# Optimization experiments

Measured on AMD Instinct MI355X. Metric: run time of the kernel, lower is better.

Reference implementation:

```python
import functools
import jax, jax.numpy as jnp
from jax import lax

D_MODEL = 2048
BATCH = 4
SEQ = 2048
DEPTH = 1
DEC_BATCH = 32
DEC_SEQ = 1
PAST_LEN = 16384

MIX_WIDTH = D_MODEL
ATTN_WIDTH = MIX_WIDTH // 2
GMLP_WIDTH = MIX_WIDTH - ATTN_WIDTH
HEAD_DIM = 64
N_HEADS = ATTN_WIDTH // HEAD_DIM
N_KV_HEADS = 4
GQA_GROUP = N_HEADS // N_KV_HEADS
KV_WIDTH = N_KV_HEADS * HEAD_DIM
WINDOW = 128
ROPE_THETA = 500000.0
ROPE_DIM = HEAD_DIM // 4
CHUNK = 128
GMLP_GROUP_DIM = 128
N_GMLP_GROUPS = GMLP_WIDTH // GMLP_GROUP_DIM
D_FF = ((8 * D_MODEL // 3 + 127) // 128) * 128
N_SUB = 3
ALPHA = (2.0 * DEPTH) ** 0.25
BETA = (8.0 * DEPTH) ** -0.25
LN_EPS = 1e-5
Q_END = ATTN_WIDTH
K_END = Q_END + KV_WIDTH
V_END = K_END + KV_WIDTH
U_END = V_END + GMLP_WIDTH
IN_WIDTH = U_END + GMLP_WIDTH


def layer_norm(x, g, b):
    xf = x.astype(jnp.float32)
    mu = xf.mean(-1, keepdims=True)
    var = jnp.square(xf - mu).mean(-1, keepdims=True)
    return ((xf - mu) * lax.rsqrt(var + LN_EPS) * g + b).astype(x.dtype)


def rms_norm(x, g):
    xf = x.astype(jnp.float32)
    return (xf * lax.rsqrt(jnp.square(xf).mean(-1, keepdims=True) + LN_EPS) * g).astype(x.dtype)


def partial_rope(x, pos):
    half = ROPE_DIM // 2
    inv = ROPE_THETA ** (-(jnp.arange(half, dtype=jnp.float32) * 2.0) / ROPE_DIM)
    ang = pos.astype(jnp.float32)[:, None] * inv[None, :]
    cos = jnp.cos(ang)[None, :, None, :]
    sin = jnp.sin(ang)[None, :, None, :]
    xr = x[..., :ROPE_DIM].astype(jnp.float32)
    x1, x2 = xr[..., :half], xr[..., half:]
    rot = jnp.concatenate([x1 * cos - x2 * sin, x2 * cos + x1 * sin], -1).astype(x.dtype)
    return jnp.concatenate([rot, x[..., ROPE_DIM:]], -1)


def sink_attention(q, k, v, mask, sinks):
    s = jnp.einsum('...qkgd,...ckd->...kgqc', q.astype(jnp.float32), k.astype(jnp.float32)) * (HEAD_DIM ** -0.5)
    s = jnp.where(mask, s, -jnp.inf)
    sink = sinks.astype(jnp.float32).reshape(N_KV_HEADS, GQA_GROUP, 1, 1)
    m = jnp.maximum(s.max(-1, keepdims=True), sink)
    p = jnp.exp(s - m)
    w = p / (p.sum(-1, keepdims=True) + jnp.exp(sink - m))
    return jnp.einsum('...kgqc,...ckd->...qkgd', w.astype(v.dtype), v)


def spatial_mix(vn, w_s, b_s):
    t = vn.shape[-3]
    w = jnp.where(jnp.tril(jnp.ones((t, t), dtype=bool)), w_s[:, :t, :t], 0.0).astype(vn.dtype)
    mix = jnp.einsum('gij,...jgd->...igd', w, vn)
    return mix + b_s[:, :t].T[:, :, None].astype(vn.dtype)


def gmlp_branch(pu, pv, gn_g, gn_b, w_s, b_s):
    u = jax.nn.gelu(pu)
    v = jax.nn.gelu(pv)
    grp = v.shape[:-1] + (N_GMLP_GROUPS, GMLP_GROUP_DIM)
    vn = layer_norm(v.reshape(grp), gn_g.reshape(N_GMLP_GROUPS, GMLP_GROUP_DIM), gn_b.reshape(N_GMLP_GROUPS, GMLP_GROUP_DIM))
    gated = u.reshape(grp) * spatial_mix(vn, w_s, b_s)
    return gated.reshape(u.shape), vn.reshape(v.shape)


def split_projection(p):
    return p[..., :Q_END], p[..., Q_END:K_END], p[..., K_END:V_END], p[..., V_END:U_END], p[..., U_END:IN_WIDTH]


def mix_output(attn, gm, out_g, w_o):
    merged = jnp.concatenate([rms_norm(attn, out_g[:ATTN_WIDTH]), rms_norm(gm, out_g[ATTN_WIDTH:])], -1)
    return merged @ w_o


def mixer_prompt(h, w_in, sinks, gn_g, gn_b, w_s, b_s, out_g, w_o):
    b, s, _ = h.shape
    q, k, v, pu, pv = split_projection(h @ w_in)
    pos = jnp.arange(s)
    q = partial_rope(q.reshape(b, s, N_HEADS, HEAD_DIM), pos)
    k = partial_rope(k.reshape(b, s, N_KV_HEADS, HEAD_DIM), pos)
    v = v.reshape(b, s, N_KV_HEADS, HEAD_DIM)
    nb = s // WINDOW
    qb = q.reshape(b, nb, WINDOW, N_KV_HEADS, GQA_GROUP, HEAD_DIM)

    def band_keys(t):
        prev = jnp.concatenate([jnp.zeros_like(t[:, :WINDOW]), t[:, :-WINDOW]], 1)
        return jnp.concatenate([prev.reshape(b, nb, WINDOW, N_KV_HEADS, HEAD_DIM),
                                t.reshape(b, nb, WINDOW, N_KV_HEADS, HEAD_DIM)], 2)

    kb, vb = band_keys(k), band_keys(v)
    qi = jnp.arange(WINDOW)[:, None]
    ci = jnp.arange(2 * WINDOW)[None, :]
    rel = WINDOW + qi - ci
    band = (rel >= 0) & (rel < WINDOW)
    valid = band[None] & ((jnp.arange(nb)[:, None, None] > 0) | (ci >= WINDOW)[None])
    attn = sink_attention(qb, kb, vb, valid[:, None, None], sinks).reshape(b, s, ATTN_WIDTH)
    nc = s // CHUNK
    gm, _ = gmlp_branch(pu.reshape(b, nc, CHUNK, GMLP_WIDTH), pv.reshape(b, nc, CHUNK, GMLP_WIDTH), gn_g, gn_b, w_s, b_s)
    gm = gm.reshape(b, s, GMLP_WIDTH)
    buf = min(WINDOW, s)
    return mix_output(attn, gm, out_g, w_o), (k[:, s - buf:], v[:, s - buf:])


def mixer_sample(h, cache_k, cache_v, w_in, sinks, gn_g, gn_b, w_s, b_s, out_g, w_o):
    b, t, _ = h.shape
    buf = cache_k.shape[1]
    q, k, v, pu, pv = split_projection(h @ w_in)
    pos = PAST_LEN + jnp.arange(t)
    q = partial_rope(q.reshape(b, t, N_HEADS, HEAD_DIM), pos)
    k = partial_rope(k.reshape(b, t, N_KV_HEADS, HEAD_DIM), pos)
    v = v.reshape(b, t, N_KV_HEADS, HEAD_DIM)
    k_all = jnp.concatenate([cache_k.astype(k.dtype), k], 1)
    v_all = jnp.concatenate([cache_v.astype(v.dtype), v], 1)
    kpos = PAST_LEN - buf + jnp.arange(buf + t)
    rel = pos[:, None] - kpos[None, :]
    mask = (rel >= 0) & (rel < WINDOW)
    attn = sink_attention(q.reshape(b, t, N_KV_HEADS, GQA_GROUP, HEAD_DIM), k_all, v_all, mask[None, None], sinks)
    attn = attn.reshape(b, t, ATTN_WIDTH)
    gm, vn = gmlp_branch(pu, pv, gn_g, gn_b, w_s, b_s)
    return mix_output(attn, gm, out_g, w_o), (k_all[:, t:], v_all[:, t:], vn)


def swiglu(h, w_up, w_down):
    up = h @ w_up
    return (jax.nn.silu(up[..., D_FF:]) * up[..., :D_FF]) @ w_down


def run_layer(x, c, mixer, w_ada, b_ada, ln_g, ln_b, w_up, w_down):
    mod = (jax.nn.silu(c) @ w_ada + b_ada).reshape(c.shape[0], N_SUB, 3, D_MODEL)
    shift, scale, gate = mod[:, :, 0, None], mod[:, :, 1, None], mod[:, :, 2, None]

    def modulate(t, i):
        return t * (1.0 + scale[:, i]) + shift[:, i]

    x = layer_norm(ALPHA * x + 0.5 * gate[:, 0] * swiglu(modulate(x, 0), w_up[0], w_down[0]), ln_g[0], ln_b[0])
    mixed, states = mixer(modulate(x, 1))
    x = layer_norm(ALPHA * x + gate[:, 1] * mixed, ln_g[1], ln_b[1])
    x = layer_norm(ALPHA * x + 0.5 * gate[:, 2] * swiglu(modulate(x, 2), w_up[1], w_down[1]), ln_g[2], ln_b[2])
    return x, states


def setup_inputs(seed: int = 0) -> dict:
    key = jax.random.key(seed)
    ks = jax.random.split(key, 22)
    buf = min(WINDOW, PAST_LEN)

    def nrm(k, shape, scale=1.0):
        return scale * jax.random.normal(k, shape, jnp.float32)

    return {
        "x_prompt": nrm(ks[0], (BATCH, SEQ, D_MODEL)),
        "x_sample": nrm(ks[1], (DEC_BATCH, DEC_SEQ, D_MODEL)),
        "cache_k_win": nrm(ks[2], (DEPTH, DEC_BATCH, buf, N_KV_HEADS, HEAD_DIM)),
        "cache_v_win": nrm(ks[3], (DEPTH, DEC_BATCH, buf, N_KV_HEADS, HEAD_DIM)),
        "c_prompt": nrm(ks[4], (BATCH, D_MODEL)),
        "c_sample": nrm(ks[5], (DEC_BATCH, D_MODEL)),
        "w_ada": nrm(ks[6], (DEPTH, D_MODEL, N_SUB * 3 * D_MODEL), 0.5 * D_MODEL ** -0.5),
        "b_ada": nrm(ks[7], (DEPTH, N_SUB * 3 * D_MODEL), 0.02),
        "ln_g": 1.0 + nrm(ks[8], (DEPTH, N_SUB, D_MODEL), 0.02),
        "ln_b": nrm(ks[9], (DEPTH, N_SUB, D_MODEL), 0.02),
        "w_ffn_up": nrm(ks[10], (DEPTH, 2, D_MODEL, 2 * D_FF), D_MODEL ** -0.5),
        "w_ffn_down": nrm(ks[11], (DEPTH, 2, D_FF, D_MODEL), BETA * D_FF ** -0.5),
        "w_in": nrm(ks[12], (DEPTH, D_MODEL, IN_WIDTH), D_MODEL ** -0.5),
        "attn_sinks": nrm(ks[13], (DEPTH, N_HEADS), 0.5),
        "gmlp_norm_g": 1.0 + nrm(ks[14], (DEPTH, GMLP_WIDTH), 0.02),
        "gmlp_norm_b": nrm(ks[15], (DEPTH, GMLP_WIDTH), 0.02),
        "w_spatial": nrm(ks[16], (DEPTH, N_GMLP_GROUPS, CHUNK, CHUNK), CHUNK ** -0.5),
        "b_spatial": 1.0 + nrm(ks[17], (DEPTH, N_GMLP_GROUPS, CHUNK), 0.02),
        "out_norm_g": 1.0 + nrm(ks[18], (DEPTH, MIX_WIDTH), 0.02),
        "w_o": nrm(ks[19], (DEPTH, MIX_WIDTH, D_MODEL), BETA * MIX_WIDTH ** -0.5),
    }


def reference(x_prompt, x_sample, cache_k_win, cache_v_win, c_prompt, c_sample, w_ada, b_ada, ln_g, ln_b,
              w_ffn_up, w_ffn_down, w_in, attn_sinks, gmlp_norm_g, gmlp_norm_b, w_spatial, b_spatial,
              out_norm_g, w_o):
    yp, ys = x_prompt, x_sample
    kp, vp, kss, vss, gvs = [], [], [], [], []
    for l in range(DEPTH):
        mix_w = (w_in[l], attn_sinks[l], gmlp_norm_g[l], gmlp_norm_b[l], w_spatial[l], b_spatial[l], out_norm_g[l], w_o[l])
        common = (w_ada[l], b_ada[l], ln_g[l], ln_b[l], w_ffn_up[l], w_ffn_down[l])
        yp, (k_new, v_new) = run_layer(yp, c_prompt, functools.partial(mixer_prompt, w_in=mix_w[0], sinks=mix_w[1], gn_g=mix_w[2], gn_b=mix_w[3], w_s=mix_w[4], b_s=mix_w[5], out_g=mix_w[6], w_o=mix_w[7]), *common)
        ys, (k_s, v_s, gv_s) = run_layer(ys, c_sample, functools.partial(mixer_sample, cache_k=cache_k_win[l], cache_v=cache_v_win[l], w_in=mix_w[0], sinks=mix_w[1], gn_g=mix_w[2], gn_b=mix_w[3], w_s=mix_w[4], b_s=mix_w[5], out_g=mix_w[6], w_o=mix_w[7]), *common)
        kp.append(k_new)
        vp.append(v_new)
        kss.append(k_s)
        vss.append(v_s)
        gvs.append(gv_s)
    return (yp, ys, jnp.stack(kp), jnp.stack(vp), jnp.stack(kss), jnp.stack(vss), jnp.stack(gvs))
```

## Files before the change

### kernel.hip

```cpp
#include <hip/hip_runtime.h>
#include <hip/hip_cooperative_groups.h>
#include <cstdio>
#include <cstdint>
namespace cg = cooperative_groups;
#ifndef DUP_P0
#define DUP_P0 0
#endif
#ifndef DUP_UP
#define DUP_UP 0
#endif
#ifndef DUP_DN
#define DUP_DN 0
#endif
#ifndef DUP_MIX
#define DUP_MIX 0
#endif
#ifndef DUP_IN
#define DUP_IN 0
#endif
#ifndef DUP_WO
#define DUP_WO 0
#endif
#ifndef DUP_ROW
#define DUP_ROW 0
// ... 129 lines not shown
            }
        }
        if constexpr (FP8) asm volatile("s_nop 15\n\ts_nop 15\n\ts_nop 15\n\ts_nop 15" ::: "memory");
        if constexpr (ALIGN_EPI) { if (wr == 0) PG8_BAR; }
        if constexpr (!Epi::AFTER_DRAIN) { if constexpr (Epi::MIDK) E(acc, cur, wr, wc, fr, fq, ui); else E(acc, cur, wr, wc, fr, fq); S.done(cur); }
        if (!has_next) break;
#pragma unroll
        for (int a = 0; a < 2; ++a)
#pragma unroll
            for (int b = 0; b < 2; ++b)
#pragma unroll
                for (int m = 0; m < 4; ++m)
#pragma unroll
                    for (int n = 0; n < 2; ++n) acc[a][b][m][n] = (f32x4){0.f, 0.f, 0.f, 0.f};
        cur = nxt; cA = nA; cB = nB; ++ui;
        if constexpr (ALIGN_EPI) { if (wr == 1) PG8_BAR; }
    }
    PG8_WAIT_V(0);
    if constexpr (!ALIGN_EPI) { if (wr == 0) PG8_BAR; }
    PG8_BAR;
    if constexpr (Epi::AFTER_DRAIN) { E.fused(acc, cur, wr, wc, fr, fq, lds, wid, lane); S.done(cur); }
#undef PG8_SA
#undef PG8_SB
#undef PG8_STAGE
#undef PG8_LDA
#undef PG8_LDB
#undef PG8_MMA
#undef PG8_WAIT_V
#undef PG8_WAIT_L
#undef PG8_BAR
#undef PG8_SCHED
}
}
#define LAS __attribute__((address_space(3)))
typedef unsigned short bf16_t;
typedef short bf16x8 __attribute__((ext_vector_type(8)));
typedef float f32x4 __attribute__((ext_vector_type(4)));
typedef float f32x16 __attribute__((ext_vector_type(16)));
typedef unsigned u32x4 __attribute__((ext_vector_type(4)));
typedef unsigned u32x2 __attribute__((ext_vector_type(2)));

constexpr int DM = 2048, SEQ = 2048, MP = 8192, NS = 32, MT = MP + NS, MPAD = 8448;
constexpr int DFF = 5504, NUP = 2 * DFF, INW = 3584, NMOD = 18432, NC = 36;
constexpr int DFFP = 5632;
constexpr float W_UP_SCALE = 32.f, W_DN_SCALE = 64.f, ACT_SCALE = 4.f, W_O_SCALE = 64.f, MIX_SCALE = 4.f;
constexpr float ALPHA = 1.189207115002721f;
constexpr float LN_EPS = 1e-5f;
constexpr int LDS_BYTES = 147456;
constexpr size_t OFF_YP = 0, OFF_YS = 16777216, OFF_KWP = OFF_YS + 65536, OFF_VWP = OFF_KWP + 131072, OFF_KWS = OFF_VWP + 131072, OFF_VWS = OFF_KWS + 1048576, OFF_GVS = OFF_VWS + 1048576;
constexpr size_t MiB = 1u << 20;
constexpr size_t WS_CTL = 0, WS_MOD = 1 * MiB, WS_ROPE = 4 * MiB, WS_SS = 5 * MiB, WS_WUP = 8 * MiB, WS_WDN = 96 * MiB, WS_WIN = 140 * MiB, WS_WO = 154 * MiB,
                 WS_H = 162 * MiB, WS_ACT = 196 * MiB, WS_Y = 286 * MiB, WS_X1 = 352 * MiB, WS_Q = 418 * MiB, WS_U = 436 * MiB, WS_GV = 453 * MiB, WS_K = 470 * MiB, WS_V = 475 * MiB,
                 WS_MIX = 480 * MiB, WS_H8 = 514 * MiB, WS_END = 532 * MiB;
constexpr size_t WS_PART = WS_Y + 40 * MiB;
constexpr size_t WUP_ELEMS = (size_t)NUP * DM, WDN_ELEMS = (size_t)DM * DFF, WDN8_BYTES = (size_t)DM * DFFP;

struct Args { const float* in[20]; float* out; unsigned char* ws; };
typedef const Args __attribute__((address_space(4)))* KArgsPtr;

__device__ __forceinline__ unsigned pk2(float lo, float hi) { return pg8::cvt_pk_bf16(lo, hi); }
__device__ __forceinline__ float bf2f(unsigned short b) { return __builtin_bit_cast(float, (unsigned)b << 16); }
__device__ __forceinline__ float bflo(unsigned w) { return __builtin_bit_cast(float, w << 16); }
__device__ __forceinline__ float bfhi(unsigned w) { return __builtin_bit_cast(float, w & 0xffff0000u); }
__device__ __forceinline__ float wave_sum(float v) {
#pragma unroll
    for (int o = 1; o < 64; o <<= 1) v += __shfl_xor(v, o);
    return v;
}
__device__ __forceinline__ float wave_max(float v) {
#pragma unroll
    for (int o = 1; o < 64; o <<= 1) v = fmaxf(v, __shfl_xor(v, o));
    return v;
}
__device__ __forceinline__ float silu_f(float g) { return g * __builtin_amdgcn_rcpf(1.f + __expf(-g)); }
__device__ __forceinline__ float gelu_f(float x) { const float t = 1.5957691216057308f * (x + 0.044715f * x * x * x); return x * __builtin_amdgcn_rcpf(1.f + __expf(-t)); }
__device__ __forceinline__ bf16x8 pack8(float a0, float a1, float a2, float a3, float a4, float a5, float a6, float a7) {
    u32x4 w; w.x = pk2(a0, a1); w.y = pk2(a2, a3); w.z = pk2(a4, a5); w.w = pk2(a6, a7); return __builtin_bit_cast(bf16x8, w);
}
__device__ __forceinline__ unsigned pk4_fp8(float a, float b, float c, float d) { return (unsigned)__builtin_amdgcn_cvt_pk_fp8_f32(c, d, __builtin_amdgcn_cvt_pk_fp8_f32(a, b, 0, false), true); }
#define MFMA16(A, B, C) __builtin_amdgcn_mfma_f32_16x16x32_bf16((A), (B), (C), 0, 0, 0)

using pg8::Unit;
struct EpiSwiGLU {
    static constexpr bool PERM = true, AFTER_DRAIN = false, MIDK = false;
    unsigned char* O;
    __device__ __forceinline__ void operator()(const f32x4 (&acc)[2][2][4][2], const Unit& u, int wr, int wc, int fr, int fq) const {
        const int row0 = u.pm * 256 + wr * 64 + fr, col0 = u.pn * 128 + wc * 32 + 8 * fq;
        constexpr float IS = 1.f / W_UP_SCALE, OS = ACT_SCALE / W_UP_SCALE;
#pragma unroll
        for (int ai = 0; ai < 2; ++ai)
#pragma unroll
            for (int m = 0; m < 4; ++m) {
                unsigned char* rowp = O + (unsigned)(row0 + ai * 128 + m * 16) * (unsigned)DFFP + (unsigned)col0;
                const f32x4 v0 = acc[ai][0][m][0] * OS, v1 = acc[ai][0][m][1] * OS, g0 = acc[ai][1][m][0] * IS, g1 = acc[ai][1][m][1] * IS;
                u32x2 w;
                w.x = pk4_fp8(silu_f(g0[0]) * v0[0], silu_f(g0[1]) * v0[1], silu_f(g0[2]) * v0[2], silu_f(g0[3]) * v0[3]);
                w.y = pk4_fp8(silu_f(g1[0]) * v1[0], silu_f(g1[1]) * v1[1], silu_f(g1[2]) * v1[2], silu_f(g1[3]) * v1[3]);
                *(u32x2*)rowp = w;
            }
    }
};
template <bool XB  > struct EpiResid {
    static constexpr bool PERM = false, AFTER_DRAIN = false, MIDK = false;
    const void* xres; bf16_t* Y; const float* gate; float coef;
    __device__ __forceinline__ void operator()(const f32x4 (&acc)[2][2][4][2], const Unit& u, int wr, int wc, int fr, int fq) const {
        const int b = u.pm >> 3, col0 = u.pn * 256 + wc * 32 + 4 * fq, row0 = u.pm * 256 + wr * 64 + fr;
        f32x4 g4[2][2];
#pragma unroll
        for (int bj = 0; bj < 2; ++bj)
#pragma unroll
            for (int n = 0; n < 2; ++n) g4[bj][n] = *(const f32x4*)(gate + (size_t)b * NMOD + col0 + bj * 128 + n * 16) * coef;
#pragma unroll
        for (int ai = 0; ai < 2; ++ai)
#pragma unroll
            for (int m = 0; m < 4; ++m) {
                const unsigned off = (unsigned)(row0 + ai * 128 + m * 16) * (unsigned)DM + (unsigned)col0;
#pragma unroll
                for (int bj = 0; bj < 2; ++bj)
#pragma unroll
                    for (int n = 0; n < 2; ++n) {
                        f32x4 xr;
                        if (XB) { const u32x2 xw = *(const u32x2*)((const bf16_t*)xres + off + bj * 128 + n * 16); xr = (f32x4){bflo(xw.x), bfhi(xw.x), bflo(xw.y), bfhi(xw.y)}; }
                        else xr = *(const f32x4*)((const float*)xres + off + bj * 128 + n * 16);
                        const f32x4 y = xr * ALPHA + g4[bj][n] * acc[ai][bj][m][n]; u32x2 wv; wv.x = pk2(y[0], y[1]); wv.y = pk2(y[2], y[3]);
                        *(u32x2*)(Y + off + bj * 128 + n * 16) = wv;
                    }
            }
    }
};
struct EpiResidMix {
    static constexpr bool PERM = false, AFTER_DRAIN = false, MIDK = true;
    const bf16_t* xres; bf16_t* Y; const float* gate; const LAS float* rs;
    __device__ __forceinline__ void mid(f32x4 (&acc)[2][2][4][2], int ui, int wr, int fr) const {
#pragma unroll
        for (int ai = 0; ai < 2; ++ai)
#pragma unroll
            for (int m = 0; m < 4; ++m) {
                const float f = rs[((ui & 3) * 256 + ai * 128 + wr * 64 + m * 16 + fr) * 2];
#pragma unroll
                for (int bj = 0; bj < 2; ++bj)
#pragma unroll
                    for (int n = 0; n < 2; ++n) acc[ai][bj][m][n] = acc[ai][bj][m][n] * f;
            }
    }
    __device__ __forceinline__ void operator()(const f32x4 (&acc)[2][2][4][2], const Unit& u, int wr, int wc, int fr, int fq, int ui) const {
        const int b = u.pm >> 3, col0 = u.pn * 256 + wc * 32 + 4 * fq, row0 = u.pm * 256 + wr * 64 + fr;
        f32x4 g4[2][2];
#pragma unroll
        for (int bj = 0; bj < 2; ++bj)
#pragma unroll
            for (int n = 0; n < 2; ++n) g4[bj][n] = *(const f32x4*)(gate + (size_t)b * NMOD + col0 + bj * 128 + n * 16) * (1.0f / (W_O_SCALE * MIX_SCALE));
#pragma unroll
        for (int ai = 0; ai < 2; ++ai)
#pragma unroll
            for (int m = 0; m < 4; ++m) {
                const unsigned off = (unsigned)(row0 + ai * 128 + m * 16) * (unsigned)DM + (unsigned)col0;
                const float rg = rs[((ui & 3) * 256 + ai * 128 + wr * 64 + m * 16 + fr) * 2 + 1];
#pragma unroll
                for (int bj = 0; bj < 2; ++bj)
#pragma unroll
                    for (int n = 0; n < 2; ++n) {
                        const u32x2 xw = *(const u32x2*)(xres + off + bj * 128 + n * 16);
                        const f32x4 xr = (f32x4){bflo(xw.x), bfhi(xw.x), bflo(xw.y), bfhi(xw.y)};
                        const f32x4 y = xr * ALPHA + g4[bj][n] * (acc[ai][bj][m][n] * rg); u32x2 wv; wv.x = pk2(y[0], y[1]); wv.y = pk2(y[2], y[3]);
                        *(u32x2*)(Y + off + bj * 128 + n * 16) = wv;
                    }
            }
    }
};
__device__ __forceinline__ void rs_table(KArgsPtr a, LAS float* rs, const pg8::StaticOrder& S, int tid) {
    const float* SS = (const float*)(a->ws + WS_SS);
    const int rl = tid >> 1, hf = tid & 1;
    Unit u;
    for (int i = 0; i < 4 && S.next(i, u); ++i) {
        const f32x4* sp = (const f32x4*)(SS + (size_t)(u.pm * 256 + rl) * 24);
        float sum;
        if (hf == 0) { const f32x4 a0 = sp[0], a1 = sp[1], a2 = sp[2], a3 = sp[3]; sum = ((a0[0] + a0[1]) + (a0[2] + a0[3])) + ((a1[0] + a1[1]) + (a1[2] + a1[3])) + ((a2[0] + a2[1]) + (a2[2] + a2[3])) + ((a3[0] + a3[1]) + (a3[2] + a3[3])); }
        else { const f32x4 b0 = sp[4], b1 = sp[5]; sum = ((b0[0] + b0[1]) + (b0[2] + b0[3])) + ((b1[0] + b1[1]) + (b1[2] + b1[3])); }
        const float r = 1.f / sqrtf(sum * (1.f / 1024.f) + LN_EPS);
        const float other = __shfl_xor(r, 1);
        if (hf == 0) { rs[(i * 256 + rl) * 2] = r / other; rs[(i * 256 + rl) * 2 + 1] = other; }
    }
    __syncthreads();
}
struct EpiInProj {
    static constexpr bool PERM = false, AFTER_DRAIN = false, MIDK = false;
    bf16_t *Q, *Kb, *Vb, *U, *GV; const float* rope; float* out;
    __device__ __forceinline__ void operator()(const f32x4 (&acc)[2][2][4][2], const Unit& u, int wr, int wc, int fr, int fq) const {
        const int pn = u.pn, pm = u.pm; const bool samp = (pm == 32);
        const unsigned cl = wc * 32 + 4 * fq;
        if (pn < 6) {
            bf16_t* dst = pn < 4 ? Q + pn * 256 : (pn == 4 ? Kb : Vb);
            const unsigned ld = pn < 4 ? 1024u : 256u;
            const float qs = pn < 4 ? 0.125f : 1.f;
            const bool rot = (pn != 5) && ((wc & 1) == 0);
            float* wout = out + (samp ? (pn == 4 ? OFF_KWS : OFF_VWS) : (pn == 4 ? OFF_KWP : OFF_VWP));
#pragma unroll
            for (int ai = 0; ai < 2; ++ai)
#pragma unroll
                for (int m = 0; m < 4; ++m) {
                    const unsigned rowl = ai * 128 + wr * 64 + m * 16 + fr, row = pm * 256 + rowl;
                    f32x4 cs = {1.f, 1.f, 1.f, 1.f}, sn = {0.f, 0.f, 0.f, 0.f};
                    if (rot) { const unsigned pi = samp ? 2048u : (row & 2047u); cs = *(const f32x4*)(rope + pi * 16u + 4u * (fq & 1)); sn = *(const f32x4*)(rope + pi * 16u + 8u + 4u * (fq & 1)); }
                    const bool wwin = (pn >= 4) && (samp ? (rowl < (unsigned)NS) : ((pm & 7) == 7 && ai == 1));
                    const unsigned wrow = samp ? (rowl * 128u + 127u) : ((unsigned)(pm >> 3) * 128u + rowl - 128u);
#pragma unroll
                    for (int bj = 0; bj < 2; ++bj)
#pragma unroll
                        for (int n = 0; n < 2; ++n) {
                            f32x4 v = acc[ai][bj][m][n];
                            if (n == 0 && rot) {
                                f32x4 p; p[0] = __shfl_xor(v[0], 32); p[1] = __shfl_xor(v[1], 32); p[2] = __shfl_xor(v[2], 32); p[3] = __shfl_xor(v[3], 32);
                                v = (fq < 2) ? (v * cs - p * sn) : (v * cs + p * sn);
                            }
                            const unsigned c = bj * 128 + n * 16 + cl;
                            if (wwin) *(f32x4*)(wout + wrow * 256u + c) = v;
// ... 180 lines not shown
__device__ __forceinline__ void tr_deferred(KArgsPtr a, LAS unsigned char* lds, int tid, int first, int count, int bi, int nblk) {
    const int w = __builtin_amdgcn_readfirstlane(tid >> 6), lane = tid & 63;
    LAS float* scr = (LAS float*)(lds + w * 8448);
    const int tw = bi * 8 + w, TNW = nblk * 8;
    const int n_w = (tw < count) ? (count - tw + TNW - 1) / TNW : 0;
    for (int k = 0; k < n_w; k += 4) {
        TrItem d[4]; float v[4][32];
#pragma unroll
        for (int q = 0; q < 4; ++q) if (k + q < n_w) { tr_decode(a, first + tw + (k + q) * TNW, lane, d[q]); tr_load(d[q], v[q]); }
#pragma unroll
        for (int q = 0; q < 4; ++q) if (k + q < n_w) tr_store(d[q], v[q], scr, lane);
    }
}
__device__ __forceinline__ const float* mod_row(KArgsPtr a, int row, int sub) {
    const int b = row < MP ? (row >> 11) : (4 + row - MP);
    return (const float*)(a->ws + WS_MOD) + (size_t)b * NMOD + sub * 6144;
}
__device__ __forceinline__ void h0_phase(KArgsPtr a, int tid) {
    const unsigned lane = tid & 63; const int gw = blockIdx.x * 8 + __builtin_amdgcn_readfirstlane(tid >> 6), NGW = gridDim.x * 8;
    unsigned char* H8 = a->ws + WS_H8;
    for (int r0 = gw; r0 < MP; r0 += 4 * NGW) {
        f32x4 xv[4][8];
#pragma unroll
        for (int q = 0; q < 4; ++q) { const int row = r0 + q * NGW; if (row < MP) {
            const f32x4* xr = (const f32x4*)(row < MP ? a->in[0] + (size_t)row * DM : a->in[1] + (size_t)(row - MP) * DM);
#pragma unroll
            for (int j = 0; j < 8; ++j) xv[q][j] = __builtin_nontemporal_load(xr + (64u * j + lane)); } }
#pragma unroll
        for (int q = 0; q < 4; ++q) { const int row = r0 + q * NGW; if (row < MP) {
            const f32x4* sh = (const f32x4*)mod_row(a, row, 0); const f32x4* scl = sh + 512;
            unsigned* o = (unsigned*)(H8 + (size_t)row * DM);
#pragma unroll
            for (int j = 0; j < 8; ++j) { const unsigned c = 64u * j + lane; const f32x4 h = xv[q][j] * (scl[c] + 1.f) + sh[c]; o[c] = pk4_fp8(h[0], h[1], h[2], h[3]); } } }
    }
    const int w = __builtin_amdgcn_readfirstlane(tid >> 6);
    for (int t = blockIdx.x; t < NS; t += gridDim.x) {
        const int row = MP + t; const unsigned c = 64u * w + lane;
        const f32x4 x = ((const f32x4*)(a->in[1] + (size_t)t * DM))[c];
        const f32x4* sh = (const f32x4*)mod_row(a, row, 0); const f32x4* scl = sh + 512;
        const f32x4 h = x * (scl[c] + 1.f) + sh[c];
        ((unsigned*)(H8 + (size_t)row * DM))[c] = pk4_fp8(h[0], h[1], h[2], h[3]);
    }
}
__device__ __forceinline__ void ln_finish(KArgsPtr a, f32x4 (&v)[8], int row, unsigned lane, int li, bool final_out, int next_sub) {
    const f32x4* g4 = (const f32x4*)(a->in[8] + li * DM); const f32x4* b4 = (const f32x4*)(a->in[9] + li * DM);
    bf16_t* X1 = (bf16_t*)(a->ws + WS_X1); bf16_t* H = (bf16_t*)(a->ws + WS_H);
    float s = 0.f;
#pragma unroll
    for (int j = 0; j < 8; ++j) s += (v[j][0] + v[j][1]) + (v[j][2] + v[j][3]);
    const float mean = wave_sum(s) * (1.f / DM); float q = 0.f;
#pragma unroll
    for (int j = 0; j < 8; ++j) { v[j] = v[j] - mean; q += (v[j][0] * v[j][0] + v[j][1] * v[j][1]) + (v[j][2] * v[j][2] + v[j][3] * v[j][3]); }
    const float rstd = 1.f / sqrtf(wave_sum(q) * (1.f / DM) + LN_EPS);
    f32x4* xo = (f32x4*)(row < MP ? a->out + OFF_YP + (size_t)row * DM : a->out + OFF_YS + (size_t)(row - MP) * DM); u32x2* xb = (u32x2*)(X1 + (size_t)row * DM);
    const f32x4* sh = (const f32x4*)mod_row(a, row, final_out ? 0 : next_sub); const f32x4* scl = sh + 512;
    u32x2* ho = (u32x2*)(H + (size_t)row * DM); unsigned* ho8 = (unsigned*)(a->ws + WS_H8 + (size_t)row * DM);
#pragma unroll
    for (int j = 0; j < 8; ++j) {
        const unsigned c = 64u * j + lane; const f32x4 x = v[j] * rstd * g4[c] + b4[c]; if (final_out) xo[c] = x; else { u32x2 xw; xw.x = pk2(x[0], x[1]); xw.y = pk2(x[2], x[3]); xb[c] = xw; }
        if (!final_out) { const f32x4 h = x * (scl[c] + 1.f) + sh[c];
            if (next_sub == 2) ho8[c] = pk4_fp8(h[0], h[1], h[2], h[3]);
            else { u32x2 wv; wv.x = pk2(h[0], h[1]); wv.y = pk2(h[2], h[3]); ho[c] = wv; } }
        if (j & 1) asm volatile("" ::: "memory");
    }
}
__device__ __forceinline__ void ln_phase(KArgsPtr a, LAS unsigned char* lds, int tid, int li, bool final_out, int next_sub) {
    const unsigned lane = tid & 63; const int gw = blockIdx.x * 8 + __builtin_amdgcn_readfirstlane(tid >> 6), NGW = gridDim.x * 8;
    const bf16_t* Y = (const bf16_t*)(a->ws + WS_Y); const bf16_t* X1 = (const bf16_t*)(a->ws + WS_X1);
    for (int r0 = gw; r0 < MP; r0 += 4 * NGW) {
        f32x4 v[4][8];
#pragma unroll
        for (int q = 0; q < 4; ++q) { const int row = r0 + q * NGW; if (row < MP) { const u32x2* yr = (const u32x2*)(Y + (size_t)row * DM);
#pragma unroll
            for (int j = 0; j < 8; ++j) { const u32x2 yw = yr[64u * j + lane]; v[q][j] = (f32x4){bflo(yw.x), bfhi(yw.x), bflo(yw.y), bfhi(yw.y)}; } } }
#pragma unroll
        for (int q = 0; q < 4; ++q) { const int row = r0 + q * NGW; if (row < MP) ln_finish(a, v[q], row, lane, li, final_out, next_sub); }
    }
    const int w = __builtin_amdgcn_readfirstlane(tid >> 6);
    LAS float* red = (LAS float*)lds;
    for (int t = blockIdx.x; t < NS; t += gridDim.x) {
        const int row = MP + t; const float coef = (li == 1) ? 1.0f / (W_O_SCALE * MIX_SCALE) : 0.5f / (W_DN_SCALE * ACT_SCALE);
        const unsigned c = 64u * w + lane;
        float ra = 1.f, rg = 1.f;
        if (li == 1) {
            const float sv = (lane < 24) ? ((const float*)(a->ws + WS_SS))[(size_t)row * 24 + lane] : 0.f;
            const float sa = wave_sum(lane < 16 ? sv : 0.f), sg = wave_sum(lane >= 16 ? sv : 0.f);
            ra = 1.f / sqrtf(sa * (1.f / 1024.f) + LN_EPS); rg = 1.f / sqrtf(sg * (1.f / 1024.f) + LN_EPS);
        }
        const f32x4* xs = (const f32x4*)(a->in[1] + (size_t)t * DM); const u32x2* xsb = (const u32x2*)(X1 + (size_t)row * DM);
        const f32x4* gt = (const f32x4*)(mod_row(a, row, li) + 4096);
        const f32x4* pp = (const f32x4*)((const float*)(a->ws + WS_PART) + (size_t)t * DM);
        const f32x4 sm = (pp[c] + pp[c + 32 * 512]) * ra + (pp[c + 64 * 512] + pp[c + 96 * 512]) * rg;
        f32x4 xv; if (li == 0) xv = xs[c]; else { const u32x2 xw = xsb[c]; xv = (f32x4){bflo(xw.x), bfhi(xw.x), bflo(xw.y), bfhi(xw.y)}; }
        f32x4 v = xv * ALPHA + gt[c] * coef * sm;
        const float s = wave_sum((v[0] + v[1]) + (v[2] + v[3]));
        if (lane == 0) red[w] = s;
        __syncthreads();
        const float mean = (((red[0] + red[1]) + (red[2] + red[3])) + ((red[4] + red[5]) + (red[6] + red[7]))) * (1.f / DM);
        v = v - mean;
        const float q = wave_sum((v[0] * v[0] + v[1] * v[1]) + (v[2] * v[2] + v[3] * v[3]));
        if (lane == 0) red[8 + w] = q;
        __syncthreads();
        const float rstd = 1.f / sqrtf((((red[8] + red[9]) + (red[10] + red[11])) + ((red[12] + red[13]) + (red[14] + red[15]))) * (1.f / DM) + LN_EPS);
        const f32x4* g4 = (const f32x4*)(a->in[8] + li * DM); const f32x4* b4 = (const f32x4*)(a->in[9] + li * DM);
        const f32x4 x = v * rstd * g4[c] + b4[c];
        if (final_out) ((f32x4*)(a->out + OFF_YS + (size_t)t * DM))[c] = x;
        else {
            u32x2 xw; xw.x = pk2(x[0], x[1]); xw.y = pk2(x[2], x[3]); ((u32x2*)(a->ws + WS_X1 + (size_t)row * DM * 2))[c] = xw;
            const f32x4* sh = (const f32x4*)mod_row(a, row, next_sub); const f32x4* scl = sh + 512;
            const f32x4 h = x * (scl[c] + 1.f) + sh[c];
            if (next_sub == 2) ((unsigned*)(a->ws + WS_H8 + (size_t)row * DM))[c] = pk4_fp8(h[0], h[1], h[2], h[3]);
            else { u32x2 hw; hw.x = pk2(h[0], h[1]); hw.y = pk2(h[2], h[3]); ((u32x2*)(a->ws + WS_H + (size_t)row * DM * 2))[c] = hw; }
// ... 384 lines not shown
            __builtin_amdgcn_fence(__ATOMIC_ACQUIRE, "agent");
            xb_add(&bar[XB_XGEN(b.x)], 1u);
            asm volatile("s_waitcnt vmcnt(0)" ::: "memory");
        } else {
            XB_SPIN(xb_ld(&bar[XB_XGEN(b.x)]) == gen, bar);
            __builtin_amdgcn_fence(__ATOMIC_ACQUIRE, "agent");
            asm volatile("s_waitcnt vmcnt(0)" ::: "memory");
        }
    }
    __syncthreads();
}

__device__ __forceinline__ int fresh_tid() { int t = threadIdx.x; asm volatile("" : "+v"(t)); return t; }
__device__ __forceinline__ KArgsPtr load_args() { KArgsPtr p = (KArgsPtr)__builtin_amdgcn_kernarg_segment_ptr(); asm volatile("" : "+s"(p)); return p; }
#define LA load_args()
__global__ void __launch_bounds__(512, 2) fwd(Args kernarg_only) {
    extern __shared__ __attribute__((aligned(16))) unsigned char lds_raw[];
    LAS unsigned char* lds = (LAS unsigned char*)lds_raw;
    cg::grid_group grid = cg::this_grid();
    volatile LAS unsigned* MISC = (volatile LAS unsigned*)(lds + 131072 + 320);
    if (threadIdx.x < 32) MISC[threadIdx.x] = 0u;
    __syncthreads();
    XcdBarrier xbar = xcd_barrier_post((unsigned*)(LA->ws + WS_CTL) + 4096, MISC + 8);
    if (gridDim.x == 0x7fffffffu) grid.sync();
#define GRID_SYNC() xcd_barrier(xbar)
    const int G = gridDim.x, c = blockIdx.x;
#define tid fresh_tid()
#define mod ((float*)(LA->ws + WS_MOD))
#define WUP ((bf16_t*)(LA->ws + WS_WUP))
#define WDN ((bf16_t*)(LA->ws + WS_WDN))
#define WIN ((bf16_t*)(LA->ws + WS_WIN))
#define WO ((bf16_t*)(LA->ws + WS_WO))
#define H ((bf16_t*)(LA->ws + WS_H))
#define ACT ((bf16_t*)(LA->ws + WS_ACT))
#define Y ((bf16_t*)(LA->ws + WS_Y))
#define PARTP ((float*)(LA->ws + WS_PART))
#define X1 ((bf16_t*)(LA->ws + WS_X1))

#ifndef NO_P0
    for (int rep = 0; rep <= DUP_P0; ++rep) { p0_phase(LA, lds, tid, rep); if (rep < DUP_P0) GRID_SYNC(); }
#endif
    GRID_SYNC();
#ifndef NO_ROW
    h0_phase(LA, tid);
#if DUP_ROW
    GRID_SYNC();
    h0_phase(LA, tid);
#endif
#endif
    GRID_SYNC();
#define UP_PHASE(l) { pg8::Gemm g{(const bf16_t*)(LA->ws + WS_H8), (const bf16_t*)(LA->ws + WS_WUP + (size_t)(l) * WUP_ELEMS), MPAD, NUP, DM / 2}; pg8::StaticOrder S; S.init(MPAD, NUP, G, c); EpiSwiGLU E{LA->ws + WS_ACT}; \
      pg8::gemm_phase<EpiSwiGLU, pg8::StaticOrder, true, true, true>(lds, g, S, E);       \
      { const int rem = ((MPAD / 256) * (NUP / 256)) % G; if (rem != 0 && c >= rem) tr_deferred(LA, lds, tid, 2 * I_UP + (l) * I_DN, I_DN, c - rem, G - rem); else if (rem == 0) tr_deferred(LA, lds, tid, 2 * I_UP + (l) * I_DN, I_DN, c, G); } }
#define DOWN_PHASE(l, sub, xres, XB) { pg8::Gemm g{(const bf16_t*)(LA->ws + WS_ACT), (const bf16_t*)(LA->ws + WS_WDN + (size_t)(l) * WDN8_BYTES), MP, DM, DFFP / 2}; pg8::StaticOrder S; S.init(MP, DM, G, c); \
      EpiResid<XB> E{xres, Y, mod + (sub) * 6144 + 4096, 0.5f / (W_DN_SCALE * ACT_SCALE)}; \
      small_part<true>(lds, tid, LA->ws + WS_ACT + (size_t)MP * DFFP, LA->ws + WS_WDN + (size_t)(l) * WDN8_BYTES, DFFP, PARTP); \
      pg8::gemm_phase<EpiResid<XB>, pg8::StaticOrder, true, true, true>(lds, g, S, E); }
#ifndef NO_UP
    UP_PHASE(0)
#if DUP_UP
    GRID_SYNC();
    UP_PHASE(0)
#endif
#endif
    GRID_SYNC();
#ifndef NO_DN
    DOWN_PHASE(0, 0, LA->in[0], false)
#if DUP_DN
    GRID_SYNC();
    DOWN_PHASE(0, 0, LA->in[0], false)
#endif
#endif
    GRID_SYNC();
#ifndef NO_ROW
    ln_phase(LA, lds, tid, 0, false, 1);
#if DUP_ROW
    GRID_SYNC();
    ln_phase(LA, lds, tid, 0, false, 1);
#endif
#endif
    GRID_SYNC();
    { pg8::Gemm g{H, WIN, MPAD, INW, DM}; pg8::StaticOrder S; S.init(MPAD, INW, G, c);
      EpiInProj E{(bf16_t*)(LA->ws + WS_Q), (bf16_t*)(LA->ws + WS_K), (bf16_t*)(LA->ws + WS_V), (bf16_t*)(LA->ws + WS_U), (bf16_t*)(LA->ws + WS_GV), (const float*)(LA->ws + WS_ROPE), LA->out};

#ifndef NO_IN
      pg8::gemm_phase<EpiInProj, pg8::StaticOrder, true, true>(lds, g, S, E);
#endif
      { const int rem = ((MPAD / 256) * (INW / 256)) % G; const int bi_ = rem != 0 ? c - rem : c, nb_ = rem != 0 ? G - rem : G;
        if (rem == 0 || c >= rem) { tr_deferred(LA, lds, tid, 2 * I_UP + 2 * I_DN + I_IN, I_WO, bi_, nb_); tr_deferred(LA, lds, tid, 2 * I_UP - N_UP1_DEF, N_UP1_DEF, bi_, nb_); } }
    }
    GRID_SYNC();
#ifndef NO_MIX
    mix_phase(LA, lds, tid);
#if DUP_MIX
    GRID_SYNC();
    mix_phase(LA, lds, tid);
#endif
#endif
    GRID_SYNC();
#ifndef NO_WO
    { pg8::Gemm g{(const bf16_t*)(LA->ws + WS_H8), (const bf16_t*)(LA->ws + WS_WO), MP, DM, DM / 2}; pg8::StaticOrder S; S.init(MP, DM, G, c);
      LAS float* rs = (LAS float*)(lds + 131072 + 1024);
      rs_table(LA, rs, S, tid);
      EpiResidMix E{X1, Y, mod + 1 * 6144 + 4096, rs};
      small_part<true>(lds, tid, LA->ws + WS_H8 + (size_t)MP * DM, LA->ws + WS_WO, DM, PARTP);
      pg8::gemm_phase<EpiResidMix, pg8::StaticOrder, true, true, true>(lds, g, S, E); }
#endif
    GRID_SYNC();
#ifndef NO_ROW
    ln_phase(LA, lds, tid, 1, false, 2);
#endif
    GRID_SYNC();
#ifndef NO_UP
    UP_PHASE(1)
#if DUP_UP
    GRID_SYNC();
    UP_PHASE(1)
#endif
#endif
    GRID_SYNC();
#ifndef NO_DN
    DOWN_PHASE(1, 2, X1, true)
#if DUP_DN
    GRID_SYNC();
    DOWN_PHASE(1, 2, X1, true)
#endif
#endif
    GRID_SYNC();
#ifndef DUP_SYNC
#define DUP_SYNC 0
#endif
    for (int i = 0; i < DUP_SYNC; ++i) GRID_SYNC();
    ln_phase(LA, lds, tid, 2, true, 0);
#if DUP_ROW
    GRID_SYNC();
    ln_phase(LA, lds, tid, 2, true, 0);
#endif
#undef tid
#undef mod
#undef WUP
#undef WDN
#undef WIN
#undef WO
#undef H
#undef ACT
#undef Y
#undef X1
}

extern "C" void kernel_launch(void* const* d_in, const int* in_sizes, int n_in, void* d_out, int out_size, void* d_ws, size_t ws_size, hipStream_t stream) {
    static int grid = 0;
    if (grid == 0) {
        if (n_in != 20 || ws_size < WS_END) { fprintf(stderr, "kernel_launch: unexpected n_in %d / ws %zu\n", n_in, ws_size); grid = -1; return; }
        int dev = 0, cus = 0, per_cu = 0;
        if (hipGetDevice(&dev) != hipSuccess || hipDeviceGetAttribute(&cus, hipDeviceAttributeMultiprocessorCount, dev) != hipSuccess) { grid = -1; return; }
        if (hipFuncSetAttribute((const void*)fwd, hipFuncAttributeMaxDynamicSharedMemorySize, LDS_BYTES) != hipSuccess) { fprintf(stderr, "kernel_launch: hipFuncSetAttribute failed\n"); grid = -1; return; }
        if (hipOccupancyMaxActiveBlocksPerMultiprocessor(&per_cu, (const void*)fwd, 512, LDS_BYTES) != hipSuccess || per_cu < 1) { fprintf(stderr, "kernel_launch: occupancy query says %d\n", per_cu); }
        (void)hipGetLastError();
        grid = cus;
    }
    if (grid < 0) return;
    (void)hipMemsetAsync((char*)d_ws + WS_CTL, 0, 65536, stream);
    Args a{};
    for (int i = 0; i < 20; ++i) a.in[i] = (const float*)d_in[i];
    a.out = (float*)d_out; a.ws = (unsigned char*)d_ws;
    void* args[] = {&a};
    hipError_t e = hipLaunchCooperativeKernel((const void*)fwd, dim3(grid), dim3(512), args, LDS_BYTES, stream);
    if (e != hipSuccess) fprintf(stderr, "kernel_launch: cooperative launch failed: %s (grid %d)\n", hipGetErrorString(e), grid);
}
```

Baseline: 1.005 ms.

## Recompute LayerNorm in residual epilogues from stored row stats instead of X1

The LN phases no longer write the normalised bf16 activations (X1). They store per-row mean and rstd in a small workspace table instead. The residual epilogues of the mixer output projection and the second down-projection re-read the pre-norm Y in place and reapply the LayerNorm from those stats plus gamma and beta before adding the gated branch. This removes one full-activation write per intermediate LN, at the cost of extra per-element arithmetic and gamma/beta loads in the GEMM epilogues.

```diff
diff --git a/kernel.hip b/kernel.hip
--- a/kernel.hip
+++ b/kernel.hip
@@ -205,6 +205,7 @@
 constexpr size_t WS_CTL = 0, WS_MOD = 1 * MiB, WS_ROPE = 4 * MiB, WS_SS = 5 * MiB, WS_WUP = 8 * MiB, WS_WDN = 96 * MiB, WS_WIN = 140 * MiB, WS_WO = 154 * MiB,
                  WS_H = 162 * MiB, WS_ACT = 196 * MiB, WS_Y = 286 * MiB, WS_X1 = 352 * MiB, WS_Q = 418 * MiB, WS_U = 436 * MiB, WS_GV = 453 * MiB, WS_K = 470 * MiB, WS_V = 475 * MiB,
                  WS_MIX = 480 * MiB, WS_H8 = 514 * MiB, WS_END = 532 * MiB;
+constexpr size_t WS_STATS = WS_SS + 917504;
 constexpr size_t WS_PART = WS_Y + 40 * MiB;
 constexpr size_t WUP_ELEMS = (size_t)NUP * DM, WDN_ELEMS = (size_t)DM * DFF, WDN8_BYTES = (size_t)DM * DFFP;
 
@@ -253,9 +254,10 @@
             }
     }
 };
-template <bool XB  > struct EpiResid {
+template <int XB  > struct EpiResid {
     static constexpr bool PERM = false, AFTER_DRAIN = false, MIDK = false;
-    const void* xres; bf16_t* Y; const float* gate; float coef;
+    const void* xres; bf16_t* Y; const float* gate; static constexpr float coef = 0.5f / (W_DN_SCALE * ACT_SCALE);
+    const float* lng; const float* lnb; const float* stats;
     __device__ __forceinline__ void operator()(const f32x4 (&acc)[2][2][4][2], const Unit& u, int wr, int wc, int fr, int fq) const {
         const int b = u.pm >> 3, col0 = u.pn * 256 + wc * 32 + 4 * fq, row0 = u.pm * 256 + wr * 64 + fr;
         f32x4 g4[2][2];
@@ -263,17 +265,27 @@
         for (int bj = 0; bj < 2; ++bj)
 #pragma unroll
             for (int n = 0; n < 2; ++n) g4[bj][n] = *(const f32x4*)(gate + (size_t)b * NMOD + col0 + bj * 128 + n * 16) * coef;
+        f32x4 lg[2][2], lb[2][2];
+        if (XB == 2) {
+#pragma unroll
+            for (int bj = 0; bj < 2; ++bj)
+#pragma unroll
+                for (int n = 0; n < 2; ++n) { lg[bj][n] = *(const f32x4*)(lng + col0 + bj * 128 + n * 16); lb[bj][n] = *(const f32x4*)(lnb + col0 + bj * 128 + n * 16); }
+        }
 #pragma unroll
         for (int ai = 0; ai < 2; ++ai)
 #pragma unroll
             for (int m = 0; m < 4; ++m) {
                 const unsigned off = (unsigned)(row0 + ai * 128 + m * 16) * (unsigned)DM + (unsigned)col0;
+                float mu = 0.f, rs_ = 1.f;
+                if (XB == 2) { const unsigned r = (unsigned)(row0 + ai * 128 + m * 16); mu = stats[2 * r]; rs_ = stats[2 * r + 1]; }
 #pragma unroll
                 for (int bj = 0; bj < 2; ++bj)
 #pragma unroll
                     for (int n = 0; n < 2; ++n) {
                         f32x4 xr;
-                        if (XB) { const u32x2 xw = *(const u32x2*)((const bf16_t*)xres + off + bj * 128 + n * 16); xr = (f32x4){bflo(xw.x), bfhi(xw.x), bflo(xw.y), bfhi(xw.y)}; }
+                        if (XB == 2) { const u32x2 yw = *(const u32x2*)(Y + off + bj * 128 + n * 16); xr = ((f32x4){bflo(yw.x), bfhi(yw.x), bflo(yw.y), bfhi(yw.y)} - mu) * rs_ * lg[bj][n] + lb[bj][n]; }
+                        else if (XB == 1) { const u32x2 xw = *(const u32x2*)((const bf16_t*)xres + off + bj * 128 + n * 16); xr = (f32x4){bflo(xw.x), bfhi(xw.x), bflo(xw.y), bfhi(xw.y)}; }
                         else xr = *(const f32x4*)((const float*)xres + off + bj * 128 + n * 16);
                         const f32x4 y = xr * ALPHA + g4[bj][n] * acc[ai][bj][m][n]; u32x2 wv; wv.x = pk2(y[0], y[1]); wv.y = pk2(y[2], y[3]);
                         *(u32x2*)(Y + off + bj * 128 + n * 16) = wv;
@@ -283,7 +295,7 @@
 };
 struct EpiResidMix {
     static constexpr bool PERM = false, AFTER_DRAIN = false, MIDK = true;
-    const bf16_t* xres; bf16_t* Y; const float* gate; const LAS float* rs;
+    bf16_t* Y; const float* gate; const LAS float* rs; const float* lng; const float* lnb; const float* stats;
     __device__ __forceinline__ void mid(f32x4 (&acc)[2][2][4][2], int ui, int wr, int fr) const {
 #pragma unroll
         for (int ai = 0; ai < 2; ++ai)
@@ -303,18 +315,24 @@
         for (int bj = 0; bj < 2; ++bj)
 #pragma unroll
             for (int n = 0; n < 2; ++n) g4[bj][n] = *(const f32x4*)(gate + (size_t)b * NMOD + col0 + bj * 128 + n * 16) * (1.0f / (W_O_SCALE * MIX_SCALE));
+        f32x4 lg[2][2], lb[2][2];
+#pragma unroll
+        for (int bj = 0; bj < 2; ++bj)
+#pragma unroll
+            for (int n = 0; n < 2; ++n) { lg[bj][n] = *(const f32x4*)(lng + col0 + bj * 128 + n * 16); lb[bj][n] = *(const f32x4*)(lnb + col0 + bj * 128 + n * 16); }
 #pragma unroll
         for (int ai = 0; ai < 2; ++ai)
 #pragma unroll
             for (int m = 0; m < 4; ++m) {
                 const unsigned off = (unsigned)(row0 + ai * 128 + m * 16) * (unsigned)DM + (unsigned)col0;
                 const float rg = rs[((ui & 3) * 256 + ai * 128 + wr * 64 + m * 16 + fr) * 2 + 1];
+                const unsigned rr = (unsigned)(row0 + ai * 128 + m * 16); const float mu = stats[2 * rr], rs_ = stats[2 * rr + 1];
 #pragma unroll
                 for (int bj = 0; bj < 2; ++bj)
 #pragma unroll
                     for (int n = 0; n < 2; ++n) {
-                        const u32x2 xw = *(const u32x2*)(xres + off + bj * 128 + n * 16);
-                        const f32x4 xr = (f32x4){bflo(xw.x), bfhi(xw.x), bflo(xw.y), bfhi(xw.y)};
+                        const u32x2 yw = *(const u32x2*)(Y + off + bj * 128 + n * 16);
+                        const f32x4 xr = ((f32x4){bflo(yw.x), bfhi(yw.x), bflo(yw.y), bfhi(yw.y)} - mu) * rs_ * lg[bj][n] + lb[bj][n];
                         const f32x4 y = xr * ALPHA + g4[bj][n] * (acc[ai][bj][m][n] * rg); u32x2 wv; wv.x = pk2(y[0], y[1]); wv.y = pk2(y[2], y[3]);
                         *(u32x2*)(Y + off + bj * 128 + n * 16) = wv;
                     }
@@ -601,12 +619,13 @@
 #pragma unroll
     for (int j = 0; j < 8; ++j) { v[j] = v[j] - mean; q += (v[j][0] * v[j][0] + v[j][1] * v[j][1]) + (v[j][2] * v[j][2] + v[j][3] * v[j][3]); }
     const float rstd = 1.f / sqrtf(wave_sum(q) * (1.f / DM) + LN_EPS);
-    f32x4* xo = (f32x4*)(row < MP ? a->out + OFF_YP + (size_t)row * DM : a->out + OFF_YS + (size_t)(row - MP) * DM); u32x2* xb = (u32x2*)(X1 + (size_t)row * DM);
+    f32x4* xo = (f32x4*)(row < MP ? a->out + OFF_YP + (size_t)row * DM : a->out + OFF_YS + (size_t)(row - MP) * DM);
+    if (!final_out && lane == 0) { float* st = (float*)(a->ws + WS_STATS) + 2 * (size_t)row; st[0] = mean; st[1] = rstd; }
     const f32x4* sh = (const f32x4*)mod_row(a, row, final_out ? 0 : next_sub); const f32x4* scl = sh + 512;
     u32x2* ho = (u32x2*)(H + (size_t)row * DM); unsigned* ho8 = (unsigned*)(a->ws + WS_H8 + (size_t)row * DM);
 #pragma unroll
     for (int j = 0; j < 8; ++j) {
-        const unsigned c = 64u * j + lane; const f32x4 x = v[j] * rstd * g4[c] + b4[c]; if (final_out) xo[c] = x; else { u32x2 xw; xw.x = pk2(x[0], x[1]); xw.y = pk2(x[2], x[3]); xb[c] = xw; }
+        const unsigned c = 64u * j + lane; const f32x4 x = v[j] * rstd * g4[c] + b4[c]; if (final_out) xo[c] = x;
         if (!final_out) { const f32x4 h = x * (scl[c] + 1.f) + sh[c];
             if (next_sub == 2) ho8[c] = pk4_fp8(h[0], h[1], h[2], h[3]);
             else { u32x2 wv; wv.x = pk2(h[0], h[1]); wv.y = pk2(h[2], h[3]); ho[c] = wv; } }
@@ -1097,8 +1116,8 @@
 #define UP_PHASE(l) { pg8::Gemm g{(const bf16_t*)(LA->ws + WS_H8), (const bf16_t*)(LA->ws + WS_WUP + (size_t)(l) * WUP_ELEMS), MPAD, NUP, DM / 2}; pg8::StaticOrder S; S.init(MPAD, NUP, G, c); EpiSwiGLU E{LA->ws + WS_ACT}; \
       pg8::gemm_phase<EpiSwiGLU, pg8::StaticOrder, true, true, true>(lds, g, S, E);       \
       { const int rem = ((MPAD / 256) * (NUP / 256)) % G; if (rem != 0 && c >= rem) tr_deferred(LA, lds, tid, 2 * I_UP + (l) * I_DN, I_DN, c - rem, G - rem); else if (rem == 0) tr_deferred(LA, lds, tid, 2 * I_UP + (l) * I_DN, I_DN, c, G); } }
-#define DOWN_PHASE(l, sub, xres, XB) { pg8::Gemm g{(const bf16_t*)(LA->ws + WS_ACT), (const bf16_t*)(LA->ws + WS_WDN + (size_t)(l) * WDN8_BYTES), MP, DM, DFFP / 2}; pg8::StaticOrder S; S.init(MP, DM, G, c); \
-      EpiResid<XB> E{xres, Y, mod + (sub) * 6144 + 4096, 0.5f / (W_DN_SCALE * ACT_SCALE)}; \
+#define DOWN_PHASE(l, sub, xres, XB, LNI) { pg8::Gemm g{(const bf16_t*)(LA->ws + WS_ACT), (const bf16_t*)(LA->ws + WS_WDN + (size_t)(l) * WDN8_BYTES), MP, DM, DFFP / 2}; pg8::StaticOrder S; S.init(MP, DM, G, c); \
+      EpiResid<XB> E{xres, Y, mod + (sub) * 6144 + 4096, LA->in[8] + (LNI) * DM, LA->in[9] + (LNI) * DM, (const float*)(LA->ws + WS_STATS)}; \
       small_part<true>(lds, tid, LA->ws + WS_ACT + (size_t)MP * DFFP, LA->ws + WS_WDN + (size_t)(l) * WDN8_BYTES, DFFP, PARTP); \
       pg8::gemm_phase<EpiResid<XB>, pg8::StaticOrder, true, true, true>(lds, g, S, E); }
 #ifndef NO_UP
@@ -1110,10 +1129,10 @@
 #endif
     GRID_SYNC();
 #ifndef NO_DN
-    DOWN_PHASE(0, 0, LA->in[0], false)
+    DOWN_PHASE(0, 0, LA->in[0], 0, 0)
 #if DUP_DN
     GRID_SYNC();
-    DOWN_PHASE(0, 0, LA->in[0], false)
+    DOWN_PHASE(0, 0, LA->in[0], 0, 0)
 #endif
 #endif
     GRID_SYNC();
@@ -1147,7 +1166,7 @@
     { pg8::Gemm g{(const bf16_t*)(LA->ws + WS_H8), (const bf16_t*)(LA->ws + WS_WO), MP, DM, DM / 2}; pg8::StaticOrder S; S.init(MP, DM, G, c);
       LAS float* rs = (LAS float*)(lds + 131072 + 1024);
       rs_table(LA, rs, S, tid);
-      EpiResidMix E{X1, Y, mod + 1 * 6144 + 4096, rs};
+      EpiResidMix E{Y, mod + 1 * 6144 + 4096, rs, LA->in[8], LA->in[9], (const float*)(LA->ws + WS_STATS)};
       small_part<true>(lds, tid, LA->ws + WS_H8 + (size_t)MP * DM, LA->ws + WS_WO, DM, PARTP);
       pg8::gemm_phase<EpiResidMix, pg8::StaticOrder, true, true, true>(lds, g, S, E); }
 #endif
@@ -1165,10 +1184,10 @@
 #endif
     GRID_SYNC();
 #ifndef NO_DN
-    DOWN_PHASE(1, 2, X1, true)
+    DOWN_PHASE(1, 2, nullptr, 2, 1)
 #if DUP_DN
     GRID_SYNC();
-    DOWN_PHASE(1, 2, X1, true)
+    DOWN_PHASE(1, 2, nullptr, 2, 1)
 #endif
 #endif
     GRID_SYNC();
```

After: 979.3 us. -2.6%, faster.
